# Kernel optimization log

Measured on AMD Instinct MI355X. Metric: run time of the kernel, lower is better.

Reference implementation:

```python
"""Hybrid bidirectional encoder block: parallel S5 state-space branch and short gated-convolution branch.

One trunk layer (DEPTH layers in general):
  xn = RMSNorm(h)
  [u, z_a, v, b, c, z_b, g_a, g_b] = xn @ W_in          (single combined input projection)
  branch A (S5, bidirectional): y = Re(C_fwd s_fwd) + Re(C_bwd s_bwd) + D*u ; y = GLU(gelu(y)) ; y_a = y * silu(z_a)
  branch B (short gated conv):  y_b = b * conv3_centred(c * v) * silu(z_b)
  merged = sigmoid(g_a) * (y_a @ W_branch_a) + sigmoid(g_b) * (y_b @ W_branch_b)
  h = h + merged @ W_out
final: RMSNorm(h)

Input x: (BATCH, SEQ, D_MODEL) float32.  Output: (BATCH, SEQ, D_MODEL).
"""
import math
import jax, jax.numpy as jnp
from jax import lax
import numpy as np

D_MODEL = 1024
BATCH = 8
SEQ = 4096
DEPTH = 1

D_SSM = D_MODEL
SSM_GROUP = 16
N_GROUPS = D_SSM // SSM_GROUP
STATE = 64
N_DIR = 2
DT_MIN = 1e-3
DT_MAX = 1e-1
D_CONV = D_MODEL
CONV_W = 3
EPS = 1e-6
SPLIT_SIZES = (D_SSM, D_SSM, D_CONV, D_CONV, D_CONV, D_CONV, D_MODEL, D_MODEL)
D_IN_PROJ = sum(SPLIT_SIZES)


def rmsnorm(x, g):
    xf = x.astype(jnp.float32)
    xf = xf * lax.rsqrt(jnp.mean(xf * xf, axis=-1, keepdims=True) + EPS)
    return (xf * g.astype(jnp.float32)).astype(x.dtype)


def cmul(ar, ai, br, bi):
    """Complex multiply with separate real / imaginary parts."""
    return ar * br - ai * bi, ar * bi + ai * br


def s5_scan(u, lam_re, lam_im, log_dt, b_re, b_im, c_re, c_im, reverse):
    """One direction of an S5 layer over groups.
    u: (B, L, G, H) float32; lam_*: (G, P); log_dt: (G,); b_*: (G, P, H); c_*: (G, H, P).
    Returns Re(C s_t): (B, L, G, H)."""
    lam_re = lam_re.astype(jnp.float32)
    lam_im = lam_im.astype(jnp.float32)
    dt = jnp.exp(log_dt.astype(jnp.float32))[:, None]
    mag = jnp.exp(lam_re * dt)
    ab_re, ab_im = mag * jnp.cos(lam_im * dt), mag * jnp.sin(lam_im * dt)
    den = lam_re * lam_re + lam_im * lam_im
    nr, ni = ab_re - 1.0, ab_im
    coef_re = (nr * lam_re + ni * lam_im) / den
    coef_im = (ni * lam_re - nr * lam_im) / den
    bb_re, bb_im = cmul(coef_re[..., None], coef_im[..., None],
                        b_re.astype(jnp.float32), b_im.astype(jnp.float32))
    bu_re = jnp.einsum('blgh,gph->blgp', u, bb_re)
    bu_im = jnp.einsum('blgh,gph->blgp', u, bb_im)
    a_re = jnp.broadcast_to(ab_re, bu_re.shape)
    a_im = jnp.broadcast_to(ab_im, bu_re.shape)

    def combine(e1, e2):
        a1r, a1i, b1r, b1i = e1
        a2r, a2i, b2r, b2i = e2
        ar, ai = cmul(a2r, a2i, a1r, a1i)
        tr, ti = cmul(a2r, a2i, b1r, b1i)
        return ar, ai, tr + b2r, ti + b2i

    _, _, s_re, s_im = lax.associative_scan(combine, (a_re, a_im, bu_re, bu_im),
                                            axis=1, reverse=reverse)
    return (jnp.einsum('blgp,ghp->blgh', s_re, c_re.astype(jnp.float32))
            - jnp.einsum('blgp,ghp->blgh', s_im, c_im.astype(jnp.float32)))


def setup_inputs(seed: int = 0) -> dict:
    key = jax.random.key(seed)
    ks = jax.random.split(key, 20)
    f32 = jnp.float32
    x = jax.random.normal(ks[0], (BATCH, SEQ, D_MODEL), f32)
    norm_g = 1.0 + 0.02 * jax.random.normal(ks[1], (DEPTH, D_MODEL), f32)
    w_in = jax.random.normal(ks[2], (DEPTH, D_MODEL, D_IN_PROJ), f32) * D_MODEL ** -0.5
    n = jnp.arange(STATE, dtype=f32)
    lam_re = -0.5 + 0.01 * jax.random.normal(ks[3], (DEPTH, N_DIR, N_GROUPS, STATE), f32)
    lam_im = math.pi * n + 0.01 * jax.random.normal(ks[4], (DEPTH, N_DIR, N_GROUPS, STATE), f32)
    log_dt = jax.random.uniform(ks[5], (DEPTH, N_DIR, N_GROUPS), f32,
                                minval=math.log(DT_MIN), maxval=math.log(DT_MAX))
    b_scale = (2.0 * SSM_GROUP) ** -0.5
    c_scale = (2.0 * STATE) ** -0.5
    ssm_b_re = jax.random.normal(ks[6], (DEPTH, N_DIR, N_GROUPS, STATE, SSM_GROUP), f32) * b_scale
    ssm_b_im = jax.random.normal(ks[7], (DEPTH, N_DIR, N_GROUPS, STATE, SSM_GROUP), f32) * b_scale
    ssm_c_re = jax.random.normal(ks[8], (DEPTH, N_DIR, N_GROUPS, SSM_GROUP, STATE), f32) * c_scale
    ssm_c_im = jax.random.normal(ks[9], (DEPTH, N_DIR, N_GROUPS, SSM_GROUP, STATE), f32) * c_scale
    ssm_d = jax.random.normal(ks[10], (DEPTH, D_SSM), f32)
    w_glu = jax.random.normal(ks[11], (DEPTH, D_SSM, D_SSM), f32) * D_SSM ** -0.5
    conv_w = jax.random.normal(ks[12], (DEPTH, CONV_W, D_CONV), f32) * CONV_W ** -0.5
    conv_b = 0.01 * jax.random.normal(ks[13], (DEPTH, D_CONV), f32)
    w_branch_a = jax.random.normal(ks[14], (DEPTH, D_SSM, D_MODEL), f32) * D_SSM ** -0.5
    w_branch_b = jax.random.normal(ks[15], (DEPTH, D_CONV, D_MODEL), f32) * D_CONV ** -0.5
    w_out = jax.random.normal(ks[16], (DEPTH, D_MODEL, D_MODEL), f32) * D_MODEL ** -0.5
    final_g = 1.0 + 0.02 * jax.random.normal(ks[17], (D_MODEL,), f32)
    return {"x": x, "norm_g": norm_g, "w_in": w_in, "lam_re": lam_re, "lam_im": lam_im,
            "log_dt": log_dt, "ssm_b_re": ssm_b_re, "ssm_b_im": ssm_b_im,
            "ssm_c_re": ssm_c_re, "ssm_c_im": ssm_c_im, "ssm_d": ssm_d, "w_glu": w_glu,
            "conv_w": conv_w, "conv_b": conv_b, "w_branch_a": w_branch_a,
            "w_branch_b": w_branch_b, "w_out": w_out, "final_g": final_g}


def reference(x, norm_g, w_in, lam_re, lam_im, log_dt, ssm_b_re, ssm_b_im, ssm_c_re,
              ssm_c_im, ssm_d, w_glu, conv_w, conv_b, w_branch_a, w_branch_b, w_out,
              final_g):
    B, L, _ = x.shape
    split_idx = [int(i) for i in np.cumsum(np.array(SPLIT_SIZES))[:-1]]
    h = x
    for layer in range(DEPTH):
        xn = rmsnorm(h, norm_g[layer])
        proj = jnp.einsum('bld,de->ble', xn, w_in[layer])
        u, z_a, v, b_g, c_g, z_b, g_a, g_b = jnp.split(proj, split_idx, axis=-1)

        uf = u.astype(jnp.float32).reshape(B, L, N_GROUPS, SSM_GROUP)
        y = ssm_d[layer].astype(jnp.float32).reshape(N_GROUPS, SSM_GROUP) * uf
        for d in range(N_DIR):
            y = y + s5_scan(uf, lam_re[layer, d], lam_im[layer, d], log_dt[layer, d],
                            ssm_b_re[layer, d], ssm_b_im[layer, d],
                            ssm_c_re[layer, d], ssm_c_im[layer, d], reverse=(d == 1))
        y = jax.nn.gelu(y.reshape(B, L, D_SSM).astype(x.dtype))
        y = y * jax.nn.sigmoid(jnp.einsum('ble,ef->blf', y, w_glu[layer]))
        y_a = y * jax.nn.silu(z_a)

        cv = c_g * v
        pad = (CONV_W - 1) // 2
        cvp = jnp.pad(cv, ((0, 0), (pad, CONV_W - 1 - pad), (0, 0)))
        conv = conv_b[layer]
        for k in range(CONV_W):
            conv = conv + cvp[:, k:k + L] * conv_w[layer, k]
        y_b = b_g * conv * jax.nn.silu(z_b)

        o_a = jnp.einsum('ble,ed->bld', y_a, w_branch_a[layer])
        o_b = jnp.einsum('ble,ed->bld', y_b, w_branch_b[layer])
        merged = jax.nn.sigmoid(g_a) * o_a + jax.nn.sigmoid(g_b) * o_b
        h = h + jnp.einsum('bld,de->ble', merged, w_out[layer])
    return rmsnorm(h, final_g)
```

## Files before the change

### kernel.hip

```cpp
#include <hip/hip_runtime.h>
#include <hip/hip_cooperative_groups.h>
#include <cstdio>
#include <cstdint>
namespace cg = cooperative_groups;
namespace pg8 {
#define PG8_LAS __attribute__((address_space(3)))
typedef unsigned short bf16_t;
typedef short bf16x8 __attribute__((ext_vector_type(8)));
typedef float f32x4 __attribute__((ext_vector_type(4)));
typedef unsigned u32x4 __attribute__((ext_vector_type(4)));
constexpr int BM = 256, BK = 64, HALF = 128, HTB = HALF * BK * 2  , STAGE_BYTES = 8 * HTB, NXCD = 8, WGM = 8;

__host__ __device__ __forceinline__ int lds_byte(int r, int c) { const int st = (r >> 4) * 2 + (c >> 5), rr = r & 15, cc = c & 31, ob = rr * 64 + cc * 2; return st * 1024 + (ob ^ (((ob >> 9) & 1) << 5)); }
__host__ __device__ __forceinline__ void stage_rc(int b, int& R, int& C) { const int st = b / 1024, sb = b % 1024, swz = sb ^ (((sb >> 9) & 1) << 5); R = (st >> 1) * 16 + swz / 64; C = (st & 1) * 32 + (swz % 64) / 2; }
__host__ __device__ __forceinline__ int perm32(int rho) { const int n = rho >> 4, i = rho & 15; return 8 * (i >> 2) + 4 * n + (i & 3); }

struct Unit { int pm, pn; };
struct Gemm { const bf16_t* A; const bf16_t* Bt; int lda, ldb, K; };

struct StaticOrder {
    int nM, nN, nwg, G, c;
    __host__ __device__ void init(int M, int N, int G_, int c_) { nM = M / BM; nN = N / BM; nwg = nM * nN; G = G_; c = c_; }
    __host__ __device__ bool next(int i, Unit& u) const {
        const long L = (long)i * G + c; if (L >= nwg) return false;
        int wgid = (int)L; { const int q = nwg / NXCD, r = nwg % NXCD, xcd = wgid % NXCD, off = wgid / NXCD; wgid = (xcd < r ? xcd * (q + 1) : r * (q + 1) + (xcd - r) * q) + off; }
        const int nig = WGM * nN, gid = wgid / nig, fm = gid * WGM, gsz = (nM - fm) < WGM ? (nM - fm) : WGM;
        u.pm = fm + ((wgid % nig) % gsz); u.pn = (wgid % nig) / gsz; return true;
    }
    __device__ __forceinline__ void a_ready(const Unit&) const {}
    __device__ __forceinline__ void done(const Unit&) const {}
};

template <class Epi, class Sched, bool ALIGN_EPI = false, bool SP2 = false>
__device__ __forceinline__ void gemm_phase(PG8_LAS unsigned char* lds, const Gemm g, const Sched& S, const Epi& E) {
    const int tid = threadIdx.x, wid = __builtin_amdgcn_readfirstlane(tid >> 6), lane = tid & 63, wr = wid >> 2, wc = wid & 3, fr = lane & 15, fq = lane >> 4;
    const int K = g.K, nt = K / BK;
    unsigned voffA[2], voffB[2];
#pragma unroll
    for (int i = 0; i < 2; ++i) { int R, C; stage_rc(tid * 16 + i * 8192, R, C); const int Rb = Epi::PERM ? ((R & ~31) + perm32(R & 31)) : R;
        voffA[i] = (unsigned)(R * g.lda + C) * 2u; voffB[i] = (unsigned)(Rb * g.ldb + C) * 2u; }
    const size_t kstep = (size_t)(BK * 2);
    const size_t hstepA = (size_t)HALF * g.lda * 2, hstepB = (size_t)HALF * g.ldb * 2;
    const size_t tstepA = 2 * hstepA, tstepB = 2 * hstepB;
    const unsigned ldsw = (unsigned)wid * 1024u;
    const int aoff = lds_byte(wr * 64 + fr, fq * 8), boff = lds_byte(wc * 32 + fr, fq * 8);
#define PG8_SA(b, h) (((b) * 2 + (h)) * HTB)
#define PG8_SB(b, h) ((4 + (b) * 2 + (h)) * HTB)
#define PG8_STAGE(bufoff, gbase, voff) do { _Pragma("unroll") for (int _i = 0; _i < 2; ++_i) \
        __builtin_amdgcn_global_load_lds((const unsigned*)((const char*)(gbase) + (voff)[_i]), (PG8_LAS unsigned*)(lds + (bufoff) + ldsw + _i * 8192), 16, 0, 0); } while (0)
#define PG8_LDA(dst, b, h) do { _Pragma("unroll") for (int m = 0; m < 4; ++m) _Pragma("unroll") for (int k = 0; k < 2; ++k) dst[m][k] = *(const PG8_LAS bf16x8*)(lds + PG8_SA(b, h) + aoff + m * 2048 + k * 1024); } while (0)
#define PG8_LDB(dst, b, h) do { _Pragma("unroll") for (int n = 0; n < 2; ++n) _Pragma("unroll") for (int k = 0; k < 2; ++k) dst[n][k] = *(const PG8_LAS bf16x8*)(lds + PG8_SB(b, h) + boff + n * 2048 + k * 1024); } while (0)
#define PG8_MMA(ai, bj, At, Bt) do { __builtin_amdgcn_s_setprio(1); _Pragma("unroll") for (int m = 0; m < 4; ++m) _Pragma("unroll") for (int n = 0; n < 2; ++n) _Pragma("unroll") for (int k = 0; k < 2; ++k) \
        acc[ai][bj][m][n] = __builtin_amdgcn_mfma_f32_16x16x32_bf16(Bt[n][k], At[m][k], acc[ai][bj][m][n], 0, 0, 0); __builtin_amdgcn_s_setprio(0); } while (0)
#define PG8_WAIT_V(n) asm volatile("s_waitcnt vmcnt(" #n ")" ::: "memory")
#define PG8_WAIT_L(n) asm volatile("s_waitcnt lgkmcnt(" #n ")" ::: "memory")
#define PG8_BAR __builtin_amdgcn_s_barrier()
#define PG8_SCHED __builtin_amdgcn_sched_barrier(0)
    Unit cur, nxt; int ui = 0;
    if (!S.next(0, cur)) return;
    f32x4 acc[2][2][4][2];
#pragma unroll
    for (int a = 0; a < 2; ++a)
#pragma unroll
        for (int b = 0; b < 2; ++b)
#pragma unroll
            for (int m = 0; m < 4; ++m)
#pragma unroll
                for (int n = 0; n < 2; ++n) acc[a][b][m][n] = (f32x4){0.f, 0.f, 0.f, 0.f};
    bf16x8 At[4][2], B0[2][2], B1[2][2];
    const char* cA = (const char*)g.A + (size_t)cur.pm * tstepA; const char* cB = (const char*)g.Bt + (size_t)cur.pn * tstepB;
    S.a_ready(cur);
    if constexpr (SP2) {
        PG8_STAGE(PG8_SB(0, 0), cB, voffB); PG8_STAGE(PG8_SB(0, 1), cB + hstepB, voffB); PG8_STAGE(PG8_SA(0, 0), cA, voffA); PG8_STAGE(PG8_SA(0, 1), cA + hstepA, voffA);
        if (wr == 1) PG8_BAR;
        PG8_WAIT_V(2); PG8_BAR;
        PG8_STAGE(PG8_SB(1, 0), cB + kstep, voffB); PG8_STAGE(PG8_SA(1, 0), cA + kstep, voffA); PG8_STAGE(PG8_SB(1, 1), cB + hstepB + kstep, voffB);
        PG8_WAIT_V(6); PG8_BAR;
    } else {
        PG8_STAGE(PG8_SB(0, 0), cB, voffB); PG8_STAGE(PG8_SA(0, 0), cA, voffA); PG8_STAGE(PG8_SB(0, 1), cB + hstepB, voffB); PG8_STAGE(PG8_SA(0, 1), cA + hstepA, voffA);
        if (wr == 1) PG8_BAR;
        PG8_WAIT_V(4); PG8_BAR;
        PG8_STAGE(PG8_SB(1, 0), cB + kstep, voffB); PG8_STAGE(PG8_SA(1, 0), cA + kstep, voffA); PG8_STAGE(PG8_SB(1, 1), cB + hstepB + kstep, voffB);
        PG8_WAIT_V(6); PG8_BAR;
    }
    for (;;) {
        const bool has_next = S.next(ui + 1, nxt);
        const char* nA = has_next ? (const char*)g.A + (size_t)nxt.pm * tstepA : cA; const char* nB = has_next ? (const char*)g.Bt + (size_t)nxt.pn * tstepB : cB;
        for (int t = 0; t < nt; t += 2) {
            const bool last = (t == nt - 2);
            const char* a1 = cA + (size_t)(t + 1) * kstep;
            const char* a2 = last ? nA : cA + (size_t)(t + 2) * kstep; const char* b2 = last ? nB : cB + (size_t)(t + 2) * kstep;
            const char* a3 = a2 + kstep; const char* b3 = b2 + kstep;
            if (last && has_next) S.a_ready(nxt);
            if constexpr (SP2) {
            PG8_LDB(B0, 0, 0); PG8_LDB(B1, 0, 1); PG8_SCHED; PG8_LDA(At, 0, 0); PG8_STAGE(PG8_SA(1, 1), a1 + hstepA, voffA);
            PG8_WAIT_V(8); PG8_WAIT_L(0); PG8_BAR; PG8_MMA(0, 0, At, B0); PG8_MMA(0, 1, At, B1); PG8_BAR; PG8_SCHED;
            PG8_LDA(At, 0, 1); PG8_STAGE(PG8_SB(0, 0), b2, voffB); PG8_STAGE(PG8_SB(0, 1), b2 + hstepB, voffB); PG8_STAGE(PG8_SA(0, 0), a2, voffA);
            PG8_WAIT_V(8); PG8_WAIT_L(0); PG8_BAR; PG8_MMA(1, 0, At, B0); PG8_MMA(1, 1, At, B1); PG8_BAR; PG8_SCHED;
            PG8_LDB(B0, 1, 0); PG8_LDB(B1, 1, 1); PG8_SCHED; PG8_LDA(At, 1, 0); PG8_STAGE(PG8_SA(0, 1), a2 + hstepA, voffA);
            PG8_WAIT_V(8); PG8_WAIT_L(0); PG8_BAR; PG8_MMA(0, 0, At, B0); PG8_MMA(0, 1, At, B1); PG8_BAR; PG8_SCHED;
            PG8_LDA(At, 1, 1); PG8_STAGE(PG8_SB(1, 0), b3, voffB); PG8_STAGE(PG8_SB(1, 1), b3 + hstepB, voffB); PG8_STAGE(PG8_SA(1, 0), a3, voffA);
            PG8_WAIT_V(8); PG8_WAIT_L(0); PG8_BAR; PG8_MMA(1, 0, At, B0); PG8_MMA(1, 1, At, B1); PG8_BAR; PG8_SCHED;
            } else {
            PG8_LDB(B0, 0, 0); PG8_SCHED; PG8_LDA(At, 0, 0); PG8_STAGE(PG8_SA(1, 1), a1 + hstepA, voffA);
            PG8_WAIT_L(8); PG8_BAR; PG8_WAIT_L(0); PG8_MMA(0, 0, At, B0); PG8_BAR; PG8_SCHED;
            PG8_LDB(B1, 0, 1); PG8_STAGE(PG8_SB(0, 0), b2, voffB);
            PG8_BAR; PG8_WAIT_L(0); PG8_MMA(0, 1, At, B1); PG8_BAR;
            PG8_LDA(At, 0, 1); PG8_STAGE(PG8_SA(0, 0), a2, voffA);
            PG8_BAR; PG8_WAIT_L(0); PG8_MMA(1, 0, At, B0); PG8_BAR; PG8_SCHED;
            PG8_STAGE(PG8_SB(0, 1), b2 + hstepB, voffB);
            PG8_WAIT_V(6); PG8_BAR; PG8_MMA(1, 1, At, B1); PG8_BAR;
            PG8_LDB(B0, 1, 0); PG8_SCHED; PG8_LDA(At, 1, 0); PG8_STAGE(PG8_SA(0, 1), a2 + hstepA, voffA);
            PG8_WAIT_L(8); PG8_BAR; PG8_WAIT_L(0); PG8_MMA(0, 0, At, B0); PG8_BAR; PG8_SCHED;
            PG8_LDB(B1, 1, 1); PG8_STAGE(PG8_SB(1, 0), b3, voffB);
            PG8_BAR; PG8_WAIT_L(0); PG8_MMA(0, 1, At, B1); PG8_BAR;
            PG8_LDA(At, 1, 1); PG8_STAGE(PG8_SA(1, 0), a3, voffA);
            PG8_BAR; PG8_WAIT_L(0); PG8_MMA(1, 0, At, B0); PG8_BAR; PG8_SCHED;
            PG8_STAGE(PG8_SB(1, 1), b3 + hstepB, voffB);
            PG8_WAIT_V(6); PG8_BAR; PG8_MMA(1, 1, At, B1); PG8_BAR;
            }
        }
        if constexpr (ALIGN_EPI) { if (wr == 0) PG8_BAR; }
        if constexpr (!Epi::AFTER_DRAIN) { E(acc, cur, wr, wc, fr, fq); S.done(cur); }
        if (!has_next) break;
#pragma unroll
        for (int a = 0; a < 2; ++a)
#pragma unroll
            for (int b = 0; b < 2; ++b)
#pragma unroll
                for (int m = 0; m < 4; ++m)
#pragma unroll
                    for (int n = 0; n < 2; ++n) acc[a][b][m][n] = (f32x4){0.f, 0.f, 0.f, 0.f};
        cur = nxt; cA = nA; cB = nB; ++ui;
        if constexpr (ALIGN_EPI) { if (wr == 1) PG8_BAR; }
    }
    PG8_WAIT_V(0);
    if constexpr (!ALIGN_EPI) { if (wr == 0) PG8_BAR; }
    PG8_BAR;
    if constexpr (Epi::AFTER_DRAIN) { E.fused(acc, cur, wr, wc, fr, fq, lds, wid, lane); S.done(cur); }
#undef PG8_SA
#undef PG8_SB
#undef PG8_STAGE
#undef PG8_LDA
#undef PG8_LDB
#undef PG8_MMA
#undef PG8_WAIT_V
#undef PG8_WAIT_L
#undef PG8_BAR
#undef PG8_SCHED
}
}
namespace pg8 {
typedef __bf16 bf16x2n __attribute__((ext_vector_type(2)));
typedef float f32x2n __attribute__((ext_vector_type(2)));
__device__ __forceinline__ unsigned cvt_pk_bf16(float lo, float hi) { const f32x2n v = {lo, hi}; const bf16x2n b = __builtin_convertvector(v, bf16x2n); return __builtin_bit_cast(unsigned, b); }
__device__ __forceinline__ float fsig(float x) { return __builtin_amdgcn_rcpf(1.0f + __builtin_amdgcn_exp2f(-1.44269504089f * x)); }
__device__ __forceinline__ float fsilu(float x) { return x * fsig(x); }
__device__ __forceinline__ float fgelu(float y) { return y * fsig(1.59576912161f * (y + 0.044715f * y * y * y)); }
__device__ __forceinline__ f32x4 vsig(f32x4 v) { return (f32x4){fsig(v[0]), fsig(v[1]), fsig(v[2]), fsig(v[3])}; }
__device__ __forceinline__ f32x4 vsilu(f32x4 v) { return (f32x4){fsilu(v[0]), fsilu(v[1]), fsilu(v[2]), fsilu(v[3])}; }
__device__ __forceinline__ f32x4 vgelu(f32x4 v) { return (f32x4){fgelu(v[0]), fgelu(v[1]), fgelu(v[2]), fgelu(v[3])}; }
__device__ __forceinline__ u32x4 pack8(f32x4 a, f32x4 b) { u32x4 w; w.x = cvt_pk_bf16(a[0], a[1]); w.y = cvt_pk_bf16(a[2], a[3]); w.z = cvt_pk_bf16(b[0], b[1]); w.w = cvt_pk_bf16(b[2], b[3]); return w; }
__device__ __forceinline__ void unpack8(u32x4 w, f32x4& a, f32x4& b) {
    a[0] = __uint_as_float(w.x << 16); a[1] = __uint_as_float(w.x & 0xffff0000u); a[2] = __uint_as_float(w.y << 16); a[3] = __uint_as_float(w.y & 0xffff0000u);
    b[0] = __uint_as_float(w.z << 16); b[1] = __uint_as_float(w.z & 0xffff0000u); b[2] = __uint_as_float(w.w << 16); b[3] = __uint_as_float(w.w & 0xffff0000u); }

struct EpiP1 {
    static constexpr bool PERM = true, AFTER_DRAIN = false;
    bf16_t *ACAT, *SZA, *CV, *BZ, *SGA, *SGB; int pn_off;
    __device__ __forceinline__ void operator()(const f32x4 (&acc)[2][2][4][2], const Unit& u, int wr, int wc, int fr, int fq) const {
        const int pn = u.pn + pn_off, row0 = u.pm * BM + wr * 64 + fr, cl = wc * 32 + 8 * fq;
        if (pn < 4) {
#pragma unroll
            for (int ai = 0; ai < 2; ++ai)
#pragma unroll
                for (int m = 0; m < 4; ++m) { const int r = row0 + ai * HALF + m * 16;
#pragma unroll
                    for (int bj = 0; bj < 2; ++bj) { const int col = pn * 256 + bj * HALF + cl, g = col >> 4, h0 = col & 15;
                        *(u32x4*)(ACAT + ((size_t)(g * 1024 + (r >> 5)) * 768 + (r & 31) * 16 + h0)) = pack8(acc[ai][bj][m][0], acc[ai][bj][m][1]); } }
        } else if (pn < 12) {
#pragma unroll
            for (int ai = 0; ai < 2; ++ai)
#pragma unroll
                for (int m = 0; m < 4; ++m) { bf16_t* rowp = CV + (size_t)(row0 + ai * HALF + m * 16) * 1024 + (pn - 4) * 128 + cl;
                    *(u32x4*)rowp = pack8(acc[ai][0][m][0] * acc[ai][1][m][0], acc[ai][0][m][1] * acc[ai][1][m][1]); }
        } else if (pn < 20) {
#pragma unroll
            for (int ai = 0; ai < 2; ++ai)
#pragma unroll
                for (int m = 0; m < 4; ++m) { bf16_t* rowp = BZ + (size_t)(row0 + ai * HALF + m * 16) * 1024 + (pn - 12) * 128 + cl;
                    *(u32x4*)rowp = pack8(acc[ai][0][m][0] * vsilu(acc[ai][1][m][0]), acc[ai][0][m][1] * vsilu(acc[ai][1][m][1])); }
        } else if (pn < 24) {
#pragma unroll
            for (int ai = 0; ai < 2; ++ai)
#pragma unroll
                for (int m = 0; m < 4; ++m) { bf16_t* rowp = SZA + (size_t)(row0 + ai * HALF + m * 16) * 1024 + (pn - 20) * 256 + cl;
#pragma unroll
                    for (int bj = 0; bj < 2; ++bj) *(u32x4*)(rowp + bj * HALF) = pack8(vsilu(acc[ai][bj][m][0]), vsilu(acc[ai][bj][m][1])); }
        } else {
            bf16_t* base = pn < 28 ? SGA + (pn - 24) * 256 : SGB + (pn - 28) * 256;
#pragma unroll
            for (int ai = 0; ai < 2; ++ai)
#pragma unroll
                for (int m = 0; m < 4; ++m) { bf16_t* rowp = base + (size_t)(row0 + ai * HALF + m * 16) * 1024 + cl;
#pragma unroll
                    for (int bj = 0; bj < 2; ++bj) *(u32x4*)(rowp + bj * HALF) = pack8(vsig(acc[ai][bj][m][0]), vsig(acc[ai][bj][m][1])); }
        }
    }
};
struct EpiE {
    static constexpr bool PERM = true, AFTER_DRAIN = false;
    bf16_t* E;
    __device__ __forceinline__ void operator()(const f32x4 (&acc)[2][2][4][2], const Unit& u, int wr, int wc, int fr, int fq) const {
        const int row0 = u.pm * BM + wr * 64 + fr, cl = wc * 32 + 8 * fq;
#pragma unroll
        for (int ai = 0; ai < 2; ++ai)
#pragma unroll
            for (int m = 0; m < 4; ++m) { bf16_t* rowp = E + (size_t)(row0 + ai * HALF + m * 16) * 256 + cl;
#pragma unroll
                for (int bj = 0; bj < 2; ++bj) *(u32x4*)(rowp + bj * HALF) = pack8(acc[ai][bj][m][0], acc[ai][bj][m][1]); }
    }
};
struct EpiY {
    static constexpr bool PERM = true, AFTER_DRAIN = false;
    bf16_t* GY;
    __device__ __forceinline__ void operator()(const f32x4 (&acc)[2][2][4][2], const Unit& u, int wr, int wc, int fr, int fq) const {
        const int g = u.pm >> 2, n0 = (u.pm & 3) * 256 + wr * 64 + fr, oc0 = (u.pn & 1) * 256 + wc * 32 + 8 * fq;
#pragma unroll
        for (int ai = 0; ai < 2; ++ai)
#pragma unroll
            for (int m = 0; m < 4; ++m) { const int n = n0 + ai * HALF + m * 16, b = n >> 7, c = n & 127;
#pragma unroll
                for (int bj = 0; bj < 2; ++bj) { const int oc = oc0 + bj * HALF, i = oc >> 4, h0 = oc & 15; const size_t tok = (size_t)b * 4096 + c * 32 + i;
                    *(u32x4*)(GY + tok * 1024 + g * 16 + h0) = pack8(vgelu(acc[ai][bj][m][0]), vgelu(acc[ai][bj][m][1])); } }
    }
};
struct EpiGLU {
    static constexpr bool PERM = true, AFTER_DRAIN = false;
    const bf16_t *GY, *SZA; bf16_t* YA;
    __device__ __forceinline__ void operator()(const f32x4 (&acc)[2][2][4][2], const Unit& u, int wr, int wc, int fr, int fq) const {
        const int row0 = u.pm * BM + wr * 64 + fr, col0 = u.pn * BM + wc * 32 + 8 * fq;
#pragma unroll
        for (int ai = 0; ai < 2; ++ai)
#pragma unroll
            for (int m = 0; m < 4; ++m) { const size_t off = (size_t)(row0 + ai * HALF + m * 16) * 1024 + col0;
#pragma unroll
                for (int bj = 0; bj < 2; ++bj) { f32x4 g0, g1, z0, z1; unpack8(*(const u32x4*)(GY + off + bj * HALF), g0, g1); unpack8(*(const u32x4*)(SZA + off + bj * HALF), z0, z1);
                    *(u32x4*)(YA + off + bj * HALF) = pack8(g0 * vsig(acc[ai][bj][m][0]) * z0, g1 * vsig(acc[ai][bj][m][1]) * z1); } }
    }
};
template <bool ADD> struct EpiGate {
    static constexpr bool PERM = true, AFTER_DRAIN = false;
    const bf16_t *SG, *PREV; bf16_t* O;
    __device__ __forceinline__ void operator()(const f32x4 (&acc)[2][2][4][2], const Unit& u, int wr, int wc, int fr, int fq) const {
        const int row0 = u.pm * BM + wr * 64 + fr, col0 = u.pn * BM + wc * 32 + 8 * fq;
#pragma unroll
        for (int ai = 0; ai < 2; ++ai)
#pragma unroll
            for (int m = 0; m < 4; ++m) { const size_t off = (size_t)(row0 + ai * HALF + m * 16) * 1024 + col0;
#pragma unroll
                for (int bj = 0; bj < 2; ++bj) { f32x4 s0, s1; unpack8(*(const u32x4*)(SG + off + bj * HALF), s0, s1);
                    f32x4 v0 = s0 * acc[ai][bj][m][0], v1 = s1 * acc[ai][bj][m][1];
                    if (ADD) { f32x4 p0, p1; unpack8(*(const u32x4*)(PREV + off + bj * HALF), p0, p1); v0 += p0; v1 += p1; }
                    *(u32x4*)(O + off + bj * HALF) = pack8(v0, v1); } }
    }
};
struct EpiOut {
    static constexpr bool PERM = false, AFTER_DRAIN = false;
    const float* X; float* O; float* SSQ;
    __device__ __forceinline__ void operator()(const f32x4 (&acc)[2][2][4][2], const Unit& u, int wr, int wc, int fr, int fq) const {
        const int row0 = u.pm * BM + wr * 64 + fr, col0 = u.pn * BM + wc * 32 + 4 * fq;
#pragma unroll
        for (int ai = 0; ai < 2; ++ai)
#pragma unroll
            for (int m = 0; m < 4; ++m) { const int r = row0 + ai * HALF + m * 16; const size_t off = (size_t)r * 1024 + col0; float s = 0.f;
#pragma unroll
                for (int bj = 0; bj < 2; ++bj)
#pragma unroll
                    for (int n = 0; n < 2; ++n) { const f32x4 h = *(const f32x4*)(X + off + bj * HALF + n * 16) + acc[ai][bj][m][n];
                        *(f32x4*)(O + off + bj * HALF + n * 16) = h; s += (h[0] * h[0] + h[1] * h[1]) + (h[2] * h[2] + h[3] * h[3]); }
                s += __shfl_xor(s, 16); s += __shfl_xor(s, 32);
                if (fq == 0) SSQ[(size_t)r * 16 + u.pn * 4 + wc] = s; }
    }
};
struct GroupOrder {
    int per_g, nj, total, G, c;
    __device__ __forceinline__ bool next(int i, Unit& u) const { const int L = i * G + c; if (L >= total) return false; const int g = L / per_g, rem = L - g * per_g, r = rem / nj, j = rem - r * nj; u.pm = g * 4 + r; u.pn = g * nj + j; return true; }
    __device__ __forceinline__ void a_ready(const Unit&) const {}
    __device__ __forceinline__ void done(const Unit&) const {}
};
}

namespace pg8 {
template <class Epi, class Sched>
__device__ __forceinline__ void gemm_phase_ref(const Gemm g, const Sched& S, const Epi& E) {
    const int tid = threadIdx.x, wid = __builtin_amdgcn_readfirstlane(tid >> 6), lane = tid & 63, wr = wid >> 2, wc = wid & 3, fr = lane & 15, fq = lane >> 4;
    Unit u;
    for (int ui = 0; S.next(ui, u); ++ui) {
        f32x4 acc[2][2][4][2];
#pragma unroll
        for (int a = 0; a < 2; ++a)
#pragma unroll
            for (int b = 0; b < 2; ++b)
#pragma unroll
                for (int m = 0; m < 4; ++m)
#pragma unroll
                    for (int n = 0; n < 2; ++n) acc[a][b][m][n] = (f32x4){0.f, 0.f, 0.f, 0.f};
        const bf16_t* Ab = g.A + (size_t)u.pm * 256 * g.lda + (size_t)(wr * 64 + fr) * g.lda;
        const bf16_t* Bb = g.Bt + (size_t)u.pn * 256 * g.ldb + (size_t)(wc * 32) * g.ldb;
        for (int k = 0; k < g.K; k += 8) {
#pragma unroll
            for (int ai = 0; ai < 2; ++ai) {
                f32x4 a0[4], a1[4];
#pragma unroll
                for (int m = 0; m < 4; ++m) unpack8(*(const u32x4*)(Ab + (size_t)(ai * 128 + m * 16) * g.lda + k), a0[m], a1[m]);
#pragma unroll
                for (int bj = 0; bj < 2; ++bj)
#pragma unroll
                    for (int n = 0; n < 2; ++n)
#pragma unroll
                        for (int e = 0; e < 4; ++e) {
                            const int col = bj * 128 + (Epi::PERM ? 8 * fq + 4 * n + e : 16 * n + 4 * fq + e);
                            f32x4 b0, b1; unpack8(*(const u32x4*)(Bb + (size_t)col * g.ldb + k), b0, b1);
#pragma unroll
                            for (int m = 0; m < 4; ++m) { const f32x4 p = a0[m] * b0 + a1[m] * b1; acc[ai][bj][m][n][e] += (p[0] + p[1]) + (p[2] + p[3]); }
                        }
                asm volatile("" ::: "memory");
            }
        }
        E(acc, u, wr, wc, fr, fq);
    }
}
}
#ifndef REFMASK
#define REFMASK 0x0
#endif
#define RUN_GEMM(PH, EPI, SCHED, g, S, Ep) do { if constexpr ((REFMASK >> (PH)) & 1) pg8::gemm_phase_ref<EPI, SCHED>(g, S, Ep); else pg8::gemm_phase<EPI, SCHED, true, true>(lds, g, S, Ep); } while (0)
constexpr int NWAVES = 8, NTHR = 512;
constexpr int M = 32768, D = 1024, SEQ = 4096, NIN = 8192, NG = 64, KA = 768;
constexpr float EPS = 1e-6f;
constexpr size_t MiB = 1u << 20;
constexpr size_t WS_AT = 0, WS_SSQ = 1 * MiB, WS_WIN = 4 * MiB, WS_WGLU = 20 * MiB, WS_WA = 22 * MiB, WS_WB = 24 * MiB, WS_WOUT = 26 * MiB, WS_PT = 28 * MiB, WS_MQT = 44 * MiB;
constexpr size_t WS_XN = 96 * MiB  , WS_ACAT = 160 * MiB  , WS_E = 256 * MiB  ;
constexpr size_t WS_CV = 288 * MiB  , WS_BZ = 352 * MiB  , WS_YB = 416 * MiB  , WS_END = 480 * MiB;
constexpr int LDS_BYTES = 147456;
#define LAS __attribute__((address_space(3)))
typedef unsigned short bf16;
typedef unsigned v4u __attribute__((ext_vector_type(4)));
typedef float f32x4 __attribute__((ext_vector_type(4)));
#define LDS_WAIT() asm volatile("s_waitcnt lgkmcnt(0)" ::: "memory")
__device__ __forceinline__ unsigned pk2(float lo, float hi) { return pg8::cvt_pk_bf16(lo, hi); }
__device__ __forceinline__ float wave_sum(float v) {
#pragma unroll
    for (int o = 1; o < 64; o <<= 1) v += __shfl_xor(v, o);
    return v;
}
__device__ __forceinline__ int win_src(int j) {
    const int pn = j >> 8, jj = j & 255;
    if (pn < 4) return pn * 256 + jj;
    if (pn < 12) { const int q = pn - 4; return jj < 128 ? 2048 + q * 128 + jj : 4096 + q * 128 + (jj - 128); }
    if (pn < 20) { const int q = pn - 12; return jj < 128 ? 3072 + q * 128 + jj : 5120 + q * 128 + (jj - 128); }
    if (pn < 24) return 1024 + (pn - 20) * 256 + jj;
    if (pn < 28) return 6144 + (pn - 24) * 256 + jj;
    return 7168 + (pn - 28) * 256 + jj;
}
__device__ __forceinline__ void p0_transpose_item(const float* W, int ldw, int src_col0, bf16* WT, int K, int dst_row0, int k0, LAS float* scr, int lane) {
#pragma unroll 8
    for (int i = 0; i < 32; ++i) { const int kk = 2 * i + (lane >> 5); scr[kk * 33 + (lane & 31)] = W[(size_t)(k0 + kk) * ldw + src_col0 + (lane & 31)]; }
    LDS_WAIT(); asm volatile("" ::: "memory");
    const int c = lane & 7;
#pragma unroll
    for (int j = 0; j < 4; ++j) { const int n = (lane >> 3) + 8 * j; const LAS float* s = scr + (8 * c) * 33 + n;
        v4u o; o.x = pk2(s[0 * 33], s[1 * 33]); o.y = pk2(s[2 * 33], s[3 * 33]); o.z = pk2(s[4 * 33], s[5 * 33]); o.w = pk2(s[6 * 33], s[7 * 33]);
        *(v4u*)(WT + (size_t)(dst_row0 + n) * K + k0 + 8 * c) = o; }
    LDS_WAIT(); asm volatile("" ::: "memory");
}
struct Args { const float* in[18]; float* out; unsigned char* ws; int ph_lo, ph_hi; };

__device__ __forceinline__ void p0_ssm_setup(const Args& a, LAS unsigned char* lds, int g, int q, int tid) {
    const float *lam_re = a.in[3], *lam_im = a.in[4], *log_dt = a.in[5], *b_re = a.in[6], *b_im = a.in[7], *c_re = a.in[8], *c_im = a.in[9], *ssm_d = a.in[10];
    LAS float* Apow = (LAS float*)lds;
    LAS float* Bb = Apow + 8704;
    LAS float* Cc = Bb + 4096;
    LAS float* Kt = Cc + 4096;
    bf16* MQt = (bf16*)(a.ws + WS_MQT); bf16* Pt = (bf16*)(a.ws + WS_PT); float* ATt = (float*)(a.ws + WS_AT);
    if (tid < 128) {
        const int dir = tid >> 6, p = tid & 63, gi = dir * 64 + g;
        const float dt = expf(log_dt[gi]), lr = lam_re[gi * 64 + p], li = lam_im[gi * 64 + p];
        const float mag = expf(lr * dt), th = li * dt, k = rintf(th * 0.15915494309f);
        float r = fmaf(-k, 6.2831854820251465f, th); r = fmaf(-k, -1.7484555e-7f, r);
        const float Ar = mag * cosf(r), Ai = mag * sinf(r);
        float pr = 1.f, pi = 0.f; const int base = (dir * 64 + p) * 34;
        for (int d = 0; d <= 32; ++d) { Apow[(base + d) * 2] = pr; Apow[(base + d) * 2 + 1] = pi; const float nr_ = pr * Ar - pi * Ai, ni_ = pr * Ai + pi * Ar; pr = nr_; pi = ni_; }
        const float den = lr * lr + li * li, nr = Ar - 1.0f, ni = Ai, cr = (nr * lr + ni * li) / den, ci = (ni * lr - nr * li) / den;
        for (int h = 0; h < 16; ++h) { const float br = b_re[(gi * 64 + p) * 16 + h], bi = b_im[(gi * 64 + p) * 16 + h];
            Bb[((dir * 64 + p) * 16 + h) * 2] = cr * br - ci * bi; Bb[((dir * 64 + p) * 16 + h) * 2 + 1] = cr * bi + ci * br; }
    }
    for (int idx = tid; idx < 2048; idx += NTHR) { const int dir = idx >> 10, rem = idx & 1023; Cc[idx * 2] = c_re[(dir * 64 + g) * 1024 + rem]; Cc[idx * 2 + 1] = c_im[(dir * 64 + g) * 1024 + rem]; }
    __syncthreads();
    {
        const int hh = tid & 255, h = hh >> 4, hp = hh & 15, dir = tid >> 8;
        float acc[32];
#pragma unroll
        for (int d = 0; d < 32; ++d) acc[d] = 0.f;
        for (int p = 0; p < 64; ++p) {
            const float Cr = Cc[((dir * 16 + h) * 64 + p) * 2], Ci = Cc[((dir * 16 + h) * 64 + p) * 2 + 1], Br = Bb[((dir * 64 + p) * 16 + hp) * 2], Bi = Bb[((dir * 64 + p) * 16 + hp) * 2 + 1];
            const float Wr = Cr * Br - Ci * Bi, Wi = Cr * Bi + Ci * Br;
            const LAS float* ap = Apow + (dir * 64 + p) * 68;
#pragma unroll
            for (int d = 0; d < 32; ++d) acc[d] += Wr * ap[2 * d] - Wi * ap[2 * d + 1];
        }
#pragma unroll
        for (int d = 0; d < 32; ++d) Kt[((dir * 32 + d) * 16 + h) * 16 + hp] = acc[d];
    }
    __syncthreads();
    for (int idx = tid; idx < 128 * 96; idx += NTHR) {
        const int rowl = idx / 96, ch = idx - rowl * 96, i = 8 * q + (rowl >> 4), h = rowl & 15;
        float v[8];
        if (ch < 64) {
            const int j = ch >> 1, h0 = (ch & 1) * 8;
            if (j != i) { const LAS float* src = Kt + (((j < i ? (i - j) : 32 + (j - i)) * 16 + h) * 16 + h0);
#pragma unroll
                for (int k = 0; k < 8; ++k) v[k] = src[k];
            } else { const LAS float* s0 = Kt + (h * 16 + h0); const LAS float* s1 = Kt + ((32 * 16 + h) * 16 + h0); const float dv = ssm_d[g * 16 + h];
#pragma unroll
                for (int k = 0; k < 8; ++k) v[k] = s0[k] + s1[k] + ((h0 + k) == h ? dv : 0.f);
            }
        } else {
            const int sc0 = (ch - 64) * 8, dir = sc0 >> 7, p0 = (sc0 & 127) >> 1, e = dir ? 32 - i : i + 1;
#pragma unroll
            for (int k = 0; k < 4; ++k) { const int p = p0 + k; const float Ar = Apow[((dir * 64 + p) * 34 + e) * 2], Ai = Apow[((dir * 64 + p) * 34 + e) * 2 + 1];
                const float Cr = Cc[((dir * 16 + h) * 64 + p) * 2], Ci = Cc[((dir * 16 + h) * 64 + p) * 2 + 1];
                v[2 * k] = Cr * Ar - Ci * Ai; v[2 * k + 1] = -(Cr * Ai + Ci * Ar); }
        }
        v4u o; o.x = pk2(v[0], v[1]); o.y = pk2(v[2], v[3]); o.z = pk2(v[4], v[5]); o.w = pk2(v[6], v[7]);
        *(v4u*)(MQt + ((size_t)(g * 512 + i * 16 + h) * KA + ch * 8)) = o;
    }
    for (int idx = tid; idx < 64 * 64; idx += NTHR) {
        const int scl = idx >> 6, ch = idx & 63, sc = 64 * q + scl, dir = sc >> 7, p = (sc & 127) >> 1, ri = sc & 1, j = ch >> 1, h0 = (ch & 1) * 8, e = dir ? j : 31 - j;
        const float Ar = Apow[((dir * 64 + p) * 34 + e) * 2], Ai = Apow[((dir * 64 + p) * 34 + e) * 2 + 1];
        float v[8];
#pragma unroll
        for (int k = 0; k < 8; ++k) { const float Br = Bb[((dir * 64 + p) * 16 + h0 + k) * 2], Bi = Bb[((dir * 64 + p) * 16 + h0 + k) * 2 + 1]; v[k] = ri ? (Ar * Bi + Ai * Br) : (Ar * Br - Ai * Bi); }
        v4u o; o.x = pk2(v[0], v[1]); o.y = pk2(v[2], v[3]); o.z = pk2(v[4], v[5]); o.w = pk2(v[6], v[7]);
        *(v4u*)(Pt + ((size_t)(g * 256 + sc) * 512 + ch * 8)) = o;
    }
    if (q == 0 && tid < 128) { const int dir = tid >> 6, p = tid & 63; ATt[((g * 2 + dir) * 64 + p) * 2] = Apow[((dir * 64 + p) * 34 + 32) * 2]; ATt[((g * 2 + dir) * 64 + p) * 2 + 1] = Apow[((dir * 64 + p) * 34 + 32) * 2 + 1]; }
    __syncthreads();
}

__global__ void __launch_bounds__(NTHR, 2) s5conv_fwd(Args a) {
    extern __shared__ __attribute__((aligned(16))) unsigned char lds_raw[];
    LAS unsigned char* lds = (LAS unsigned char*)lds_raw;
    cg::grid_group grid = cg::this_grid();
    const int tid = threadIdx.x, lane = tid & 63, wave = __builtin_amdgcn_readfirstlane(tid >> 6);
    const int G = gridDim.x, bx = blockIdx.x;
    const int gw = bx * NWAVES + wave, NGW = G * NWAVES;
    unsigned char* ws = a.ws;
    bf16 *WinT = (bf16*)(ws + WS_WIN), *WgluT = (bf16*)(ws + WS_WGLU), *WaT = (bf16*)(ws + WS_WA), *WbT = (bf16*)(ws + WS_WB), *WoutT = (bf16*)(ws + WS_WOUT);
    bf16 *Pt = (bf16*)(ws + WS_PT), *MQt = (bf16*)(ws + WS_MQT), *XN = (bf16*)(ws + WS_XN), *YA = (bf16*)(ws + WS_XN), *MG = (bf16*)(ws + WS_XN), *ACAT = (bf16*)(ws + WS_ACAT), *E = (bf16*)(ws + WS_E);
    bf16 *SZA = (bf16*)(ws + WS_ACAT), *SGB = (bf16*)(ws + WS_ACAT + 64 * MiB), *CV = (bf16*)(ws + WS_CV), *GY = (bf16*)(ws + WS_CV), *OA = (bf16*)(ws + WS_CV), *BZ = (bf16*)(ws + WS_BZ), *SGA = (bf16*)(ws + WS_BZ), *YB = (bf16*)(ws + WS_YB);
    float* SSQ = (float*)(ws + WS_SSQ);
    const int lo = a.ph_lo, hi = a.ph_hi;
#define IN(k) (lo <= (k) && (k) < hi)
#define SEAM(k) do { if (IN(k) && IN((k) + 1)) grid.sync(); } while (0)

    if (IN(0)) {
        for (int u = bx; u < NG * 4; u += G) p0_ssm_setup(a, lds, u >> 2, u & 3, tid);
        LAS float* scr = (LAS float*)(lds + wave * 16384);
        for (int it = gw; it < 4096 + 4 * 512; it += NGW) {
            if (it < 4096) { const int kb = it >> 8, nb = it & 255; p0_transpose_item(a.in[2], NIN, win_src(nb * 32), WinT, D, nb * 32, kb * 64, scr, lane); }
            else { const int r = it - 4096, w = r >> 9, kb = (r & 511) >> 5, nb = r & 31;
                const float* W = w == 0 ? a.in[11] : w == 1 ? a.in[14] : w == 2 ? a.in[15] : a.in[16]; bf16* WT = w == 0 ? WgluT : w == 1 ? WaT : w == 2 ? WbT : WoutT;
                p0_transpose_item(W, D, nb * 32, WT, D, nb * 32, kb * 64, scr, lane); }
        }
        const float* ng = a.in[1];
        f32x4 gv[4];
#pragma unroll
        for (int j = 0; j < 4; ++j) gv[j] = *((const f32x4*)ng + lane + 64 * j);
        for (int m = gw; m < M; m += NGW) {
            const f32x4* xr = (const f32x4*)(a.in[0] + (size_t)m * D) + lane; f32x4 v[4]; float s = 0.f;
#pragma unroll
            for (int j = 0; j < 4; ++j) { v[j] = xr[64 * j]; s += (v[j].x * v[j].x + v[j].y * v[j].y) + (v[j].z * v[j].z + v[j].w * v[j].w); }
            const float rs = 1.0f / sqrtf(wave_sum(s) * (1.f / D) + EPS);
            unsigned long long* o8 = (unsigned long long*)(XN + (size_t)m * D) + lane;
#pragma unroll
            for (int j = 0; j < 4; ++j) { const f32x4 t = v[j] * rs * gv[j]; o8[64 * j] = (unsigned long long)pk2(t.x, t.y) | ((unsigned long long)pk2(t.z, t.w) << 32); }
        }
    }
    SEAM(0);
    if (IN(1)) {
        pg8::Gemm g{XN, WinT, D, D, D}; pg8::StaticOrder S; S.init(M, 20 * 256, G, bx);
        pg8::EpiP1 Ep{ACAT, SZA, CV, BZ, SGA, SGB, 0};
        RUN_GEMM(1, pg8::EpiP1, pg8::StaticOrder, g, S, Ep);
    }
    SEAM(1);
    if (IN(2)) {
        pg8::Gemm g{ACAT, Pt, KA, 512, 512}; pg8::GroupOrder S{4, 1, NG * 4, G, bx};
        pg8::EpiE Ep{E};
        RUN_GEMM(2, pg8::EpiE, pg8::GroupOrder, g, S, Ep);
    }
    SEAM(2);
    if (IN(3)) {
        const float* ATt = (const float*)(ws + WS_AT);
        if (wave < 4) for (int w = bx * 4 + wave; w < NG * 8 * 2; w += G * 4) {
            const int g = w >> 4, b = (w >> 1) & 7, dir = w & 1, p = lane;
            const float ar = ATt[((g * 2 + dir) * 64 + p) * 2], ai = ATt[((g * 2 + dir) * 64 + p) * 2 + 1];
            const size_t n0 = (size_t)g * 1024 + b * 128;
            const unsigned* __restrict__ Ep = (const unsigned*)(E + n0 * 256 + dir * 128) + p;
            unsigned* __restrict__ Sp = (unsigned*)(ACAT + n0 * KA + 512 + dir * 128) + p;
            float sr = 0.f, si = 0.f;
            Sp[dir ? (size_t)127 * 384 : 0] = 0u;
            for (int k0 = 0; k0 < 128; k0 += 16) {
                unsigned e[16];
#pragma unroll
                for (int i = 0; i < 16; ++i) { const int k = k0 + i, c = dir ? 127 - k : k; e[i] = (k < 127) ? Ep[(size_t)c * 128] : 0u; }
#pragma unroll
                for (int i = 0; i < 16; ++i) { const int k = k0 + i, c = dir ? 127 - k : k;
                    if (k < 127) { const float er = __uint_as_float(e[i] << 16), ei = __uint_as_float(e[i] & 0xffff0000u);
                        const float nr = ar * sr - ai * si + er, ni = ar * si + ai * sr + ei; sr = nr; si = ni; Sp[(size_t)(dir ? c - 1 : c + 1) * 384] = pk2(sr, si); } }
            }
        }
        {
            const int gt = bx * NTHR + tid, ch = gt & 127; const float *cw = a.in[12], *cb = a.in[13];
            f32x4 w0[2], w1[2], w2[2], bb[2];
#pragma unroll
            for (int k = 0; k < 2; ++k) { w0[k] = *(const f32x4*)(cw + ch * 8 + 4 * k); w1[k] = *(const f32x4*)(cw + D + ch * 8 + 4 * k); w2[k] = *(const f32x4*)(cw + 2 * D + ch * 8 + 4 * k); bb[k] = *(const f32x4*)(cb + ch * 8 + 4 * k); }
            for (int it = gt; it < M * 128; it += G * NTHR) {
                const int r = it >> 7, t = r & (SEQ - 1); const size_t off = (size_t)r * D + ch * 8;
                f32x4 c0a, c0b, c1a, c1b, c2a, c2b, za, zb;
                const v4u zero = (v4u){0u, 0u, 0u, 0u};
                pg8::unpack8(t > 0 ? *(const v4u*)(CV + off - D) : zero, c0a, c0b); pg8::unpack8(*(const v4u*)(CV + off), c1a, c1b); pg8::unpack8(t < SEQ - 1 ? *(const v4u*)(CV + off + D) : zero, c2a, c2b);
                pg8::unpack8(*(const v4u*)(BZ + off), za, zb);
                const f32x4 ya = za * (bb[0] + w0[0] * c0a + w1[0] * c1a + w2[0] * c2a), yb = zb * (bb[1] + w0[1] * c0b + w1[1] * c1b + w2[1] * c2b);
                *(v4u*)(YB + off) = pg8::pack8(ya, yb);
            }
        }
    }
    SEAM(3);
    if (IN(4)) {
        pg8::Gemm g{ACAT, MQt, KA, KA, KA}; pg8::GroupOrder S{8, 2, NG * 8, G, bx};
        pg8::EpiY Ep{GY};
        RUN_GEMM(4, pg8::EpiY, pg8::GroupOrder, g, S, Ep);
    }
    SEAM(4);
    if (IN(5)) {
        pg8::Gemm g{XN, WinT + (size_t)20 * 256 * D, D, D, D}; pg8::StaticOrder S; S.init(M, 12 * 256, G, bx);
        pg8::EpiP1 Ep{ACAT, SZA, CV, BZ, SGA, SGB, 20};
        RUN_GEMM(5, pg8::EpiP1, pg8::StaticOrder, g, S, Ep);
    }
    SEAM(5);
    if (IN(6)) {
        pg8::Gemm g{GY, WgluT, D, D, D}; pg8::StaticOrder S; S.init(M, D, G, bx);
        pg8::EpiGLU Ep{GY, SZA, YA};
        RUN_GEMM(6, pg8::EpiGLU, pg8::StaticOrder, g, S, Ep);
    }
    SEAM(6);
    if (IN(7)) {
        pg8::Gemm g{YA, WaT, D, D, D}; pg8::StaticOrder S; S.init(M, D, G, bx);
        pg8::EpiGate<false> Ep{SGA, nullptr, OA};
        RUN_GEMM(7, pg8::EpiGate<false>, pg8::StaticOrder, g, S, Ep);
    }
    SEAM(7);
    if (IN(8)) {
        pg8::Gemm g{YB, WbT, D, D, D}; pg8::StaticOrder S; S.init(M, D, G, bx);
        pg8::EpiGate<true> Ep{SGB, OA, MG};
        RUN_GEMM(8, pg8::EpiGate<true>, pg8::StaticOrder, g, S, Ep);
    }
    SEAM(8);
    if (IN(9)) {
        pg8::Gemm g{MG, WoutT, D, D, D}; pg8::StaticOrder S; S.init(M, D, G, bx);
        pg8::EpiOut Ep{a.in[0], a.out, SSQ};
        RUN_GEMM(9, pg8::EpiOut, pg8::StaticOrder, g, S, Ep);
    }
    SEAM(9);
    if (IN(10)) {
        const float* fg = a.in[17];
        f32x4 gv[4];
#pragma unroll
        for (int j = 0; j < 4; ++j) gv[j] = *((const f32x4*)fg + lane + 64 * j);
        for (int m = gw; m < M; m += NGW) {
            float s = SSQ[(size_t)m * 16 + (lane & 15)];
            s += __shfl_xor(s, 1); s += __shfl_xor(s, 2); s += __shfl_xor(s, 4); s += __shfl_xor(s, 8);
            const float rs = 1.0f / sqrtf(s * (1.f / D) + EPS);
            f32x4* hr = (f32x4*)(a.out + (size_t)m * D) + lane;
#pragma unroll
            for (int j = 0; j < 4; ++j) hr[64 * j] = hr[64 * j] * rs * gv[j];
        }
    }
#undef IN
#undef SEAM
}

#ifndef MK_PER_PHASE
#define MK_PER_PHASE 0
#endif
constexpr int N_PHASES = 11;
extern "C" void kernel_launch(void* const* d_in, const int* in_sizes, int n_in, void* d_out, int out_size, void* d_ws, size_t ws_size, hipStream_t stream) {
    static int grid = 0;
    if (grid == 0) {
        if (n_in != 18 || in_sizes[0] != M * D || out_size != M * D || ws_size < WS_END) { fprintf(stderr, "kernel_launch: unexpected shapes (n_in %d, in0 %d, out %d, ws %zu)\n", n_in, n_in > 0 ? in_sizes[0] : -1, out_size, ws_size); grid = -1; return; }
        int dev = 0, cus = 0, per_cu = 0;
        if (hipGetDevice(&dev) != hipSuccess || hipDeviceGetAttribute(&cus, hipDeviceAttributeMultiprocessorCount, dev) != hipSuccess) { grid = -1; return; }
        if (hipFuncSetAttribute((const void*)s5conv_fwd, hipFuncAttributeMaxDynamicSharedMemorySize, LDS_BYTES) != hipSuccess) { fprintf(stderr, "kernel_launch: hipFuncSetAttribute failed\n"); grid = -1; return; }
        if (hipOccupancyMaxActiveBlocksPerMultiprocessor(&per_cu, (const void*)s5conv_fwd, NTHR, LDS_BYTES) != hipSuccess || per_cu < 1) { fprintf(stderr, "kernel_launch: occupancy query says %d\n", per_cu); per_cu = 1; }
        (void)hipGetLastError();
        grid = cus * 1;
    }
    if (grid < 0) return;
    Args a{};
    for (int i = 0; i < 18; ++i) a.in[i] = (const float*)d_in[i];
    a.out = (float*)d_out; a.ws = (unsigned char*)d_ws;
#if MK_PER_PHASE
    for (int ph = 0; ph < N_PHASES; ++ph) { a.ph_lo = ph; a.ph_hi = ph + 1; hipLaunchKernelGGL(s5conv_fwd, dim3(grid), dim3(NTHR), LDS_BYTES, stream, a); }
#else
    a.ph_lo = 0; a.ph_hi = N_PHASES;
    void* args[] = {&a};
    hipError_t e = hipLaunchCooperativeKernel((const void*)s5conv_fwd, dim3(grid), dim3(NTHR), args, LDS_BYTES, stream);
    if (e != hipSuccess) fprintf(stderr, "kernel_launch: cooperative launch failed: %s (grid %d)\n", hipGetErrorString(e), grid);
#endif
}
```

Baseline: 1.407 ms.

## Replace cooperative grid.sync with hierarchical per-XCD atomic barrier between phases

Adds a two-level software grid barrier: blocks first arrive on a per-XCD counter, and the last arriver of each XCD joins a top-level counter before releasing its XCD's generation word. All phase seams except the first now use this barrier instead of cg grid.sync, aiming to cut cross-die atomic traffic and barrier latency on the multi-XCD part. The barrier words are zeroed with a memset before each launch. It brings timeout and spin-cap escape paths, relies on the XCC_ID hardware register, and its correctness depends on the release/acquire fences being sufficient.

```diff
diff --git a/kernel.hip b/kernel.hip
--- a/kernel.hip
+++ b/kernel.hip
@@ -340,7 +340,7 @@
 constexpr int M = 32768, D = 1024, SEQ = 4096, NIN = 8192, NG = 64, KA = 768;
 constexpr float EPS = 1e-6f;
 constexpr size_t MiB = 1u << 20;
-constexpr size_t WS_AT = 0, WS_SSQ = 1 * MiB, WS_WIN = 4 * MiB, WS_WGLU = 20 * MiB, WS_WA = 22 * MiB, WS_WB = 24 * MiB, WS_WOUT = 26 * MiB, WS_PT = 28 * MiB, WS_MQT = 44 * MiB;
+constexpr size_t WS_BAR = 512 * 1024  , WS_AT = 0, WS_SSQ = 1 * MiB, WS_WIN = 4 * MiB, WS_WGLU = 20 * MiB, WS_WA = 22 * MiB, WS_WB = 24 * MiB, WS_WOUT = 26 * MiB, WS_PT = 28 * MiB, WS_MQT = 44 * MiB;
 constexpr size_t WS_XN = 96 * MiB  , WS_ACAT = 160 * MiB  , WS_E = 256 * MiB  ;
 constexpr size_t WS_CV = 288 * MiB  , WS_BZ = 352 * MiB  , WS_YB = 416 * MiB  , WS_END = 480 * MiB;
 constexpr int LDS_BYTES = 147456;
@@ -375,6 +375,75 @@
         *(v4u*)(WT + (size_t)(dst_row0 + n) * K + k0 + 8 * c) = o; }
     LDS_WAIT(); asm volatile("" ::: "memory");
 }
+typedef __attribute__((address_space(1))) unsigned gu32;
+#define XB_TMO      128
+#define XB_XCNT(j)  (256  + 64 * (j))
+#define XB_XSUB(j)  (1280 + 64 * (j))
+#define XB_XGEN(j)  (2304 + 64 * (j))
+#define XB_TOP      3328
+#define XB_TOPGEN   3392
+#define XCD_BAR_WORDS 3456
+#define XB_SPIN_CAP (1u << 18)
+
+__device__ __forceinline__ unsigned xb_ld(unsigned* p)              { return __hip_atomic_load(p, __ATOMIC_RELAXED, __HIP_MEMORY_SCOPE_AGENT); }
+__device__ __forceinline__ unsigned xb_add(unsigned* p, unsigned v) { return __hip_atomic_fetch_add(p, v, __ATOMIC_RELAXED, __HIP_MEMORY_SCOPE_AGENT); }
+__device__ __forceinline__ unsigned xb_xcc_id() { return (unsigned)__builtin_amdgcn_s_getreg((3 << 11) | 20) & 0xFu; }
+#define XB_SPIN(cond, bar) do { unsigned _sp = 0; while (cond) { __builtin_amdgcn_s_sleep(1); \
+    if ((++_sp & 255u) == 0u) { if (xb_ld(&(bar)[XB_TMO])) break; if (_sp > XB_SPIN_CAP) { atomicAdd(&(bar)[XB_TMO], 1u); break; } } } } while (0)
+
+struct XcdBarrier {
+    unsigned* bar; unsigned x;
+    volatile LAS unsigned* st;
+};
+
+__device__ __forceinline__ XcdBarrier xcd_barrier_post(unsigned* bar, volatile LAS unsigned* st) {
+    XcdBarrier b; b.bar = bar; b.x = xb_xcc_id(); b.st = st;
+    if (threadIdx.x == 0) (void)xb_add(&bar[XB_XCNT(b.x)], 1u);
+    return b;
+}
+__device__ __forceinline__ void xcd_barrier_complete(unsigned* bar, unsigned x, unsigned& nloc, unsigned& nx) {
+    const unsigned G = gridDim.x * gridDim.y * gridDim.z;
+    unsigned sum, cnt, mine, sp = 0u;
+    for (;;) {
+        sum = 0u; cnt = 0u; mine = 0u;
+#pragma unroll
+        for (unsigned j = 0; j < 16; ++j) { const unsigned c = xb_ld(&bar[XB_XCNT(j)]); sum += c; cnt += (c > 0u) ? 1u : 0u; mine = (j == x) ? c : mine; }
+        if (sum == G) break;
+        __builtin_amdgcn_s_sleep(1);
+        if ((++sp & 255u) == 0u) { if (xb_ld(&bar[XB_TMO])) break; if (sp > XB_SPIN_CAP) { atomicAdd(&bar[XB_TMO], 1u); break; } }
+    }
+    nloc = mine > 0u ? mine : 1u; nx = cnt > 0u ? cnt : 1u;
+}
+
+__device__ __forceinline__ void xcd_barrier(const XcdBarrier& b) {
+    asm volatile("s_waitcnt vmcnt(0)" ::: "memory");
+    __syncthreads();
+    if (threadIdx.x == 0) {
+        unsigned* bar = b.bar;
+        __builtin_amdgcn_s_waitcnt(0);
+        unsigned nloc = b.st[0], nx = b.st[1];
+        if (nloc == 0u) { xcd_barrier_complete(bar, b.x, nloc, nx); b.st[0] = nloc; b.st[1] = nx; }
+        const unsigned old = xb_add(&bar[XB_XSUB(b.x)], 1u);
+        const unsigned gen = old / nloc;
+        if (old + 1u == (gen + 1u) * nloc) {
+            __builtin_amdgcn_fence(__ATOMIC_RELEASE, "agent");
+            asm volatile("s_waitcnt vmcnt(0)" ::: "memory");
+            const unsigned og = xb_add(&bar[XB_TOP], 1u);
+            const unsigned tg = og / nx;
+            if (og + 1u == (tg + 1u) * nx) xb_add(&bar[XB_TOPGEN], 1u);
+            else XB_SPIN(xb_ld(&bar[XB_TOPGEN]) == tg, bar);
+            __builtin_amdgcn_fence(__ATOMIC_ACQUIRE, "agent");
+            xb_add(&bar[XB_XGEN(b.x)], 1u);
+            asm volatile("s_waitcnt vmcnt(0)" ::: "memory");
+        } else {
+            XB_SPIN(xb_ld(&bar[XB_XGEN(b.x)]) == gen, bar);
+            __builtin_amdgcn_fence(__ATOMIC_ACQUIRE, "agent");
+            asm volatile("s_waitcnt vmcnt(0)" ::: "memory");
+        }
+    }
+    __syncthreads();
+}
+
 struct Args { const float* in[18]; float* out; unsigned char* ws; int ph_lo, ph_hi; };
 
 __device__ __forceinline__ void p0_ssm_setup(const Args& a, LAS unsigned char* lds, int g, int q, int tid) {
@@ -462,8 +531,12 @@
     bf16 *SZA = (bf16*)(ws + WS_ACAT), *SGB = (bf16*)(ws + WS_ACAT + 64 * MiB), *CV = (bf16*)(ws + WS_CV), *GY = (bf16*)(ws + WS_CV), *OA = (bf16*)(ws + WS_CV), *BZ = (bf16*)(ws + WS_BZ), *SGA = (bf16*)(ws + WS_BZ), *YB = (bf16*)(ws + WS_YB);
     float* SSQ = (float*)(ws + WS_SSQ);
     const int lo = a.ph_lo, hi = a.ph_hi;
+    volatile LAS unsigned* MISC = (volatile LAS unsigned*)(lds + 140000);
+    if (tid < 2) MISC[tid] = 0u;
+    __syncthreads();
+    XcdBarrier xbar = xcd_barrier_post((unsigned*)(ws + WS_BAR), MISC);
 #define IN(k) (lo <= (k) && (k) < hi)
-#define SEAM(k) do { if (IN(k) && IN((k) + 1)) grid.sync(); } while (0)
+#define SEAM(k) do { if (IN(k) && IN((k) + 1)) { if ((k) == 0) grid.sync(); else xcd_barrier(xbar); } } while (0)
 
     if (IN(0)) {
         for (int u = bx; u < NG * 4; u += G) p0_ssm_setup(a, lds, u >> 2, u & 3, tid);
@@ -615,6 +688,7 @@
     for (int ph = 0; ph < N_PHASES; ++ph) { a.ph_lo = ph; a.ph_hi = ph + 1; hipLaunchKernelGGL(s5conv_fwd, dim3(grid), dim3(NTHR), LDS_BYTES, stream, a); }
 #else
     a.ph_lo = 0; a.ph_hi = N_PHASES;
+    if (hipMemsetAsync((char*)d_ws + WS_BAR, 0, XCD_BAR_WORDS * 4, stream) != hipSuccess) { fprintf(stderr, "kernel_launch: memset of the barrier words failed\n"); return; }
     void* args[] = {&a};
     hipError_t e = hipLaunchCooperativeKernel((const void*)s5conv_fwd, dim3(grid), dim3(NTHR), args, LDS_BYTES, stream);
     if (e != hipSuccess) fprintf(stderr, "kernel_launch: cooperative launch failed: %s (grid %d)\n", hipGetErrorString(e), grid);
```

New measurement: 1.173 ms. 1.2x faster.
